# Optimization experiments

Hardware: AMD Instinct MI355X
Metric: run time of the kernel (lower is better)

The kernel has to match this reference:

```python
"""One post-norm DeepNorm hybrid decoder layer with parallel head groups.

The mixing width is split into two head groups that read the same input x:
  group A: causal sliding-window (128) grouped-query attention with learned
           per-head attention sinks, computed in banded 128-query blocks;
  group B: DSA-style sparse attention. A lightweight indexer scores every
           causal key, I[t,s] = sum_h w[t,h] * relu(q_idx[t,h] . k_idx[s]).
           Each query keeps the top min(256, L/4) keys, gathers them and
           attends to them with shared-key/value (MQA) attention.
Each group's output is multiplied by a SiLU gate path of the group's width.
The gated outputs are concatenated and passed through one output projection.
The layer output is LayerNorm(alpha * x + y).

Inputs:
  x          (BATCH, SEQ, D_MODEL) float32
  positions  (BATCH, SEQ) int32
  per-layer parameters, each stacked over DEPTH.
Output:      (BATCH, SEQ, D_MODEL)
"""
import jax, jax.numpy as jnp
from jax import lax
import numpy as np

D_MODEL = 1024
BATCH = 2
SEQ = 8192
DEPTH = 1

HEAD_DIM = 64
D_MIX = D_MODEL
SWA_WIDTH = D_MIX // 2
SWA_Q_HEADS = SWA_WIDTH // HEAD_DIM
SWA_KV_HEADS = 2
SWA_GROUP = SWA_Q_HEADS // SWA_KV_HEADS
DSA_WIDTH = D_MIX - SWA_WIDTH
DSA_Q_HEADS = DSA_WIDTH // HEAD_DIM
IDX_HEADS = 4
IDX_DIM = 64
WINDOW = 128
BLOCK = 128
TOPK_MAX = 256
ROPE_THETA = 10000.0
LN_EPS = 1e-5
ALPHA = (2.0 * DEPTH) ** 0.25
BETA = (8.0 * DEPTH) ** -0.25
COLUMN_SIZES = (
    SWA_Q_HEADS * HEAD_DIM,
    SWA_KV_HEADS * HEAD_DIM,
    SWA_KV_HEADS * HEAD_DIM,
    SWA_WIDTH,
    DSA_Q_HEADS * HEAD_DIM,
    HEAD_DIM,
    HEAD_DIM,
    DSA_WIDTH,
    IDX_HEADS * IDX_DIM,
    IDX_DIM,
    IDX_HEADS,
)
VALUE_COLUMNS = (2, 6)
N_COLS = sum(COLUMN_SIZES)


def rope(x, pos):
    d = x.shape[-1]
    inv = ROPE_THETA ** (-jnp.arange(0, d, 2, dtype=jnp.float32) / d)
    ang = pos.astype(jnp.float32)[:, :, None, None] * inv
    cos, sin = jnp.cos(ang), jnp.sin(ang)
    x1, x2 = jnp.split(x.astype(jnp.float32), 2, axis=-1)
    return jnp.concatenate([x1 * cos - x2 * sin, x2 * cos + x1 * sin], axis=-1).astype(x.dtype)


def layer_norm(x, g, b):
    xf = x.astype(jnp.float32)
    mu = jnp.mean(xf, axis=-1, keepdims=True)
    var = jnp.mean(jnp.square(xf - mu), axis=-1, keepdims=True)
    y = (xf - mu) * lax.rsqrt(var + LN_EPS) * g.astype(jnp.float32) + b.astype(jnp.float32)
    return y.astype(x.dtype)


def sliding_window_sink_attention(q, k, v, sinks):
    b, s, _, d = q.shape
    nb = s // BLOCK
    qb = q.reshape(b, nb, BLOCK, SWA_KV_HEADS, SWA_GROUP, d)

    def with_prev(t):
        t = t.reshape(b, nb, BLOCK, SWA_KV_HEADS, d)
        prev = jnp.pad(t[:, :-1], ((0, 0), (1, 0), (0, 0), (0, 0), (0, 0)))
        return jnp.concatenate([prev, t], axis=2)

    kk, vv = with_prev(k), with_prev(v)
    logits = jnp.einsum('bnqgrd,bnkgd->bngrqk', qb, kk).astype(jnp.float32) * (d ** -0.5)
    blk = jnp.arange(nb)[:, None, None]
    qpos = blk * BLOCK + jnp.arange(BLOCK)[None, :, None]
    kpos = (blk - 1) * BLOCK + jnp.arange(2 * BLOCK)[None, None, :]
    rel = qpos - kpos
    mask = (rel >= 0) & (rel < WINDOW) & (kpos >= 0)
    logits = jnp.where(mask[None, :, None, None], logits, -jnp.inf)
    sink = jnp.broadcast_to(
        sinks.astype(jnp.float32).reshape(SWA_KV_HEADS, SWA_GROUP)[None, None, :, :, None, None],
        logits.shape[:-1] + (1,))
    probs = jax.nn.softmax(jnp.concatenate([logits, sink], axis=-1), axis=-1)[..., :-1]
    out = jnp.einsum('bngrqk,bnkgd->bnqgrd', probs.astype(v.dtype), vv)
    return out.reshape(b, s, SWA_Q_HEADS * d)


def dsa_sparse_attention(q, k, v, q_idx, k_idx, w_idx):
    b, s, h, d = q.shape
    n_sel = min(TOPK_MAX, s // 4)
    nb = s // BLOCK
    key_pos = jnp.arange(s)

    def to_blocks(t):
        return jnp.moveaxis(t.reshape((b, nb, BLOCK) + t.shape[2:]), 1, 0)

    def one_block(args):
        qb, qib, wb, tpos = args
        rel = jax.nn.relu(jnp.einsum('bqhd,bsd->bqhs', qib, k_idx).astype(jnp.float32))
        score = jnp.einsum('bqhs,bqh->bqs', rel, wb.astype(jnp.float32))
        causal = key_pos[None, :] <= tpos[:, None]
        score = jnp.where(causal[None], score, -jnp.inf)
        _, idx = lax.top_k(score, n_sel)
        k_sel = jax.vmap(lambda kk, ii: kk[ii])(k, idx)
        v_sel = jax.vmap(lambda vv, ii: vv[ii])(v, idx)
        logits = jnp.einsum('bqhd,bqkd->bhqk', qb, k_sel).astype(jnp.float32) * (d ** -0.5)
        valid = idx <= tpos[None, :, None]
        logits = jnp.where(valid[:, None], logits, -jnp.inf)
        p = jax.nn.softmax(logits, axis=-1).astype(v.dtype)
        return jnp.einsum('bhqk,bqkd->bqhd', p, v_sel)

    qpos = jnp.arange(s).reshape(nb, BLOCK)
    out = lax.map(one_block, (to_blocks(q), to_blocks(q_idx), to_blocks(w_idx), qpos))
    return jnp.moveaxis(out, 0, 1).reshape(b, s, h * d)


def hybrid_layer(x, positions, w_in, b_in, sinks, w_out, b_out, ln_gain, ln_bias):
    b, s, _ = x.shape
    hcat = jnp.einsum('bsd,dc->bsc', x, w_in) + b_in
    splits = np.cumsum(COLUMN_SIZES)[:-1].tolist()
    aq, ak, av, ag, bq, bk, bv, bg, iq, ik, iw = jnp.split(hcat, splits, axis=-1)
    aq = rope(aq.reshape(b, s, SWA_Q_HEADS, HEAD_DIM), positions)
    ak = rope(ak.reshape(b, s, SWA_KV_HEADS, HEAD_DIM), positions)
    av = av.reshape(b, s, SWA_KV_HEADS, HEAD_DIM)
    a_out = sliding_window_sink_attention(aq, ak, av, sinks) * jax.nn.silu(ag)
    bq = rope(bq.reshape(b, s, DSA_Q_HEADS, HEAD_DIM), positions)
    bk = rope(bk.reshape(b, s, 1, HEAD_DIM), positions)[:, :, 0]
    iq = rope(iq.reshape(b, s, IDX_HEADS, IDX_DIM), positions)
    ik = rope(ik.reshape(b, s, 1, IDX_DIM), positions)[:, :, 0]
    iw = iw * (IDX_HEADS ** -0.5 * IDX_DIM ** -0.5)
    b_mix = dsa_sparse_attention(bq, bk, bv, iq, ik, iw) * jax.nn.silu(bg)
    y = jnp.einsum('bsc,cd->bsd', jnp.concatenate([a_out, b_mix], axis=-1), w_out) + b_out
    return layer_norm(ALPHA * x + y, ln_gain, ln_bias)


def setup_inputs(seed: int = 0) -> dict:
    key = jax.random.key(seed)
    ks = jax.random.split(key, 9)
    x = jax.random.normal(ks[0], (BATCH, SEQ, D_MODEL), jnp.float32)
    positions = jnp.broadcast_to(jnp.arange(SEQ, dtype=jnp.int32), (BATCH, SEQ))
    col_scale = jnp.concatenate([
        jnp.full((n,), BETA if i in VALUE_COLUMNS else 1.0, jnp.float32)
        for i, n in enumerate(COLUMN_SIZES)])
    w_in = jax.random.normal(ks[1], (DEPTH, D_MODEL, N_COLS), jnp.float32) * (D_MODEL ** -0.5) * col_scale
    b_in = 0.02 * jax.random.normal(ks[2], (DEPTH, N_COLS), jnp.float32)
    swa_sinks = jax.random.normal(ks[3], (DEPTH, SWA_Q_HEADS), jnp.float32)
    w_out = jax.random.normal(ks[4], (DEPTH, D_MIX, D_MODEL), jnp.float32) * (D_MIX ** -0.5) * BETA
    b_out = 0.02 * jax.random.normal(ks[5], (DEPTH, D_MODEL), jnp.float32)
    ln_gain = 1.0 + 0.02 * jax.random.normal(ks[6], (DEPTH, D_MODEL), jnp.float32)
    ln_bias = 0.02 * jax.random.normal(ks[7], (DEPTH, D_MODEL), jnp.float32)
    return {"x": x, "positions": positions, "w_in": w_in, "b_in": b_in,
            "swa_sinks": swa_sinks, "w_out": w_out, "b_out": b_out,
            "ln_gain": ln_gain, "ln_bias": ln_bias}


def reference(x, positions, w_in, b_in, swa_sinks, w_out, b_out, ln_gain, ln_bias):
    h = x
    for layer in range(DEPTH):
        h = hybrid_layer(h, positions, w_in[layer], b_in[layer], swa_sinks[layer],
                         w_out[layer], b_out[layer], ln_gain[layer], ln_bias[layer])
    return h
```

## Files before the change

kernel.hip:

```cpp
#include <hip/hip_runtime.h>
#include <hip/hip_cooperative_groups.h>
#include <cstdio>
#include <cstdint>
namespace cg = cooperative_groups;
namespace pg8 {
#define PG8_LAS __attribute__((address_space(3)))
typedef unsigned short bf16_t;
typedef short bf16x8 __attribute__((ext_vector_type(8)));
typedef float f32x4 __attribute__((ext_vector_type(4)));
typedef unsigned u32x4 __attribute__((ext_vector_type(4)));
constexpr int BM = 256, BK = 64, HALF = 128, HTB = HALF * BK * 2  , STAGE_BYTES = 8 * HTB, NXCD = 8, WGM = 8;

__host__ __device__ __forceinline__ int lds_byte(int r, int c) { const int st = (r >> 4) * 2 + (c >> 5), rr = r & 15, cc = c & 31, ob = rr * 64 + cc * 2; return st * 1024 + (ob ^ (((ob >> 9) & 1) << 5)); }
__host__ __device__ __forceinline__ void stage_rc(int b, int& R, int& C) { const int st = b / 1024, sb = b % 1024, swz = sb ^ (((sb >> 9) & 1) << 5); R = (st >> 1) * 16 + swz / 64; C = (st & 1) * 32 + (swz % 64) / 2; }
__host__ __device__ __forceinline__ int perm32(int rho) { const int n = rho >> 4, i = rho & 15; return 8 * (i >> 2) + 4 * n + (i & 3); }

struct Unit { int pm, pn; };
struct Gemm { const bf16_t* A; const bf16_t* Bt; int M, N, K; };

struct StaticOrder {
    int nM, nN, nwg, G, c;
    __host__ __device__ void init(int M, int N, int G_, int c_) { nM = M / BM; nN = N / BM; nwg = nM * nN; G = G_; c = c_; }
    __host__ __device__ bool next(int i, Unit& u) const {
        const long L = (long)i * G + c; if (L >= nwg) return false;
// ... 76 lines not shown
            PG8_WAIT_V(8); PG8_WAIT_L(0); PG8_BAR; PG8_MMA(0, 0, At, B0); PG8_MMA(0, 1, At, B1); PG8_BAR; PG8_SCHED;
            PG8_LDA(At, 1, 1); PG8_STAGE(PG8_SB(1, 0), b3, voffB); PG8_STAGE(PG8_SB(1, 1), b3 + hstep, voffB); PG8_STAGE(PG8_SA(1, 0), a3, voffA);
            PG8_WAIT_V(8); PG8_WAIT_L(0); PG8_BAR; PG8_MMA(1, 0, At, B0); PG8_MMA(1, 1, At, B1); PG8_BAR; PG8_SCHED;
            } else {
            PG8_LDB(B0, 0, 0); PG8_SCHED; PG8_LDA(At, 0, 0); PG8_STAGE(PG8_SA(1, 1), a1 + hstep, voffA);
            PG8_WAIT_L(8); PG8_BAR; PG8_WAIT_L(0); PG8_MMA(0, 0, At, B0); PG8_BAR; PG8_SCHED;
            PG8_LDB(B1, 0, 1); PG8_STAGE(PG8_SB(0, 0), b2, voffB);
            PG8_BAR; PG8_WAIT_L(0); PG8_MMA(0, 1, At, B1); PG8_BAR;
            PG8_LDA(At, 0, 1); PG8_STAGE(PG8_SA(0, 0), a2, voffA);
            PG8_BAR; PG8_WAIT_L(0); PG8_MMA(1, 0, At, B0); PG8_BAR; PG8_SCHED;
            PG8_STAGE(PG8_SB(0, 1), b2 + hstep, voffB);
            PG8_WAIT_V(6); PG8_BAR; PG8_MMA(1, 1, At, B1); PG8_BAR;
            PG8_LDB(B0, 1, 0); PG8_SCHED; PG8_LDA(At, 1, 0); PG8_STAGE(PG8_SA(0, 1), a2 + hstep, voffA);
            PG8_WAIT_L(8); PG8_BAR; PG8_WAIT_L(0); PG8_MMA(0, 0, At, B0); PG8_BAR; PG8_SCHED;
            PG8_LDB(B1, 1, 1); PG8_STAGE(PG8_SB(1, 0), b3, voffB);
            PG8_BAR; PG8_WAIT_L(0); PG8_MMA(0, 1, At, B1); PG8_BAR;
            PG8_LDA(At, 1, 1); PG8_STAGE(PG8_SA(1, 0), a3, voffA);
            PG8_BAR; PG8_WAIT_L(0); PG8_MMA(1, 0, At, B0); PG8_BAR; PG8_SCHED;
            PG8_STAGE(PG8_SB(1, 1), b3 + hstep, voffB);
            PG8_WAIT_V(6); PG8_BAR; PG8_MMA(1, 1, At, B1); PG8_BAR;
            }
        }
        if constexpr (ALIGN_EPI) { if (wr == 0) PG8_BAR; }
        if constexpr (!Epi::AFTER_DRAIN) { E(acc, cur, wr, wc, fr, fq); S.done(cur); }
        if (!has_next) break;
#pragma unroll
        for (int a = 0; a < 2; ++a)
#pragma unroll
            for (int b = 0; b < 2; ++b)
#pragma unroll
                for (int m = 0; m < 4; ++m)
#pragma unroll
                    for (int n = 0; n < 2; ++n) acc[a][b][m][n] = (f32x4){0.f, 0.f, 0.f, 0.f};
        cur = nxt; cA = nA; cB = nB; ++ui;
        if constexpr (ALIGN_EPI) { if (wr == 1) PG8_BAR; }
    }
    PG8_WAIT_V(0);
    if constexpr (!ALIGN_EPI) { if (wr == 0) PG8_BAR; }
    PG8_BAR;
    if constexpr (Epi::AFTER_DRAIN) { E.fused(acc, cur, wr, wc, fr, fq, lds, wid, lane); S.done(cur); }
#undef PG8_SA
#undef PG8_SB
#undef PG8_STAGE
#undef PG8_LDA
#undef PG8_LDB
#undef PG8_MMA
#undef PG8_WAIT_V
#undef PG8_WAIT_L
#undef PG8_BAR
#undef PG8_SCHED
}
}
#define LAS __attribute__((address_space(3)))
typedef unsigned short bf16_t;
typedef short bf16x8 __attribute__((ext_vector_type(8)));
typedef short s16x4 __attribute__((ext_vector_type(4)));
typedef float f32x4 __attribute__((ext_vector_type(4)));
typedef float f32x2 __attribute__((ext_vector_type(2)));
typedef float f32x16 __attribute__((ext_vector_type(16)));
typedef unsigned u32x4 __attribute__((ext_vector_type(4)));
typedef unsigned u32x2 __attribute__((ext_vector_type(2)));
using pg8::cvt_pk_bf16;

constexpr int SEQ = 8192, NB = 2, M = NB * SEQ, DM = 1024, NCOL = 2756, NPAD = 2816, HP = 2752;
constexpr int C_AQ = 0, C_AK = 512, C_AV = 640, C_AG = 768, C_BQ = 1280, C_BK = 1792, C_BV = 1856, C_BG = 1920, C_IQ = 2432, C_IK = 2688, C_IW = 2752;
constexpr float LOG2E = 1.4426950408889634f, QSCALE = 0.125f * LOG2E, LN_EPS = 1e-5f;
constexpr float ALPHA = 1.189207115002721f;
constexpr size_t MiB = 1u << 20;
constexpr size_t WS_CTL = 0, WS_BTIN = 2 * MiB, WS_BTOUT = 8 * MiB, WS_CS = 10 * MiB, WS_IW = 14 * MiB, WS_NSEL = 15 * MiB, WS_SEL = 16 * MiB,
                 WS_XN = 24 * MiB, WS_H = 56 * MiB, WS_MIX = 142 * MiB, WS_YPRE = 174 * MiB, WS_END = 238 * MiB;
constexpr int LDS_BYTES = 147456;
constexpr int NTHREADS = 512, NWAVES = 8;
#define MFMA32(a, b, c) __builtin_amdgcn_mfma_f32_32x32x16_bf16((a), (b), (c), 0, 0, 0)
#define LDSWAIT() asm volatile("s_waitcnt lgkmcnt(0)" ::: "memory")

__device__ __forceinline__ int crow(int i, int h) { return (i & 3) + 8 * (i >> 2) + 4 * h; }
__device__ __forceinline__ int swap45(int c) { return (c & ~48) | ((c & 16) << 1) | ((c & 32) >> 1); }
__device__ __forceinline__ float bf2f(unsigned short b) { return __uint_as_float((unsigned)b << 16); }
__device__ __forceinline__ bf16x8 ldg16(const bf16_t* p) { return *(const bf16x8*)p; }
__device__ __forceinline__ bf16x8 pack8(const f32x16& x, int s) {
  u32x4 p; p.x = cvt_pk_bf16(x[8 * s + 0], x[8 * s + 1]); p.y = cvt_pk_bf16(x[8 * s + 2], x[8 * s + 3]); p.z = cvt_pk_bf16(x[8 * s + 4], x[8 * s + 5]); p.w = cvt_pk_bf16(x[8 * s + 6], x[8 * s + 7]);
  return __builtin_bit_cast(bf16x8, p);
}
__device__ __forceinline__ s16x4 tr_read(LAS unsigned char* p) { return __builtin_amdgcn_ds_read_tr16_b64_v4i16((LAS s16x4*)p); }

struct Args { const float* x; const int* pos; const float* w_in; const float* b_in; const float* sinks; const float* w_out; const float* b_out; const float* ln_g; const float* ln_b;
              float* out; unsigned char* ws; };

__device__ __forceinline__ void p0_transpose_item(const float* W, int N, bf16_t* WT, bool perm, LAS float* scr, int item, int nblk, int lane) {
  const int kb = item / nblk, nb = item % nblk, k0 = 64 * kb, n0 = 32 * nb;
  const int nn = n0 + (lane & 31);
#pragma unroll 8
  for (int i = 0; i < 32; ++i) { const int kk = 2 * i + (lane >> 5); scr[kk * 33 + (lane & 31)] = nn < N ? W[(size_t)(k0 + kk) * N + nn] : 0.f; }
  LDSWAIT();
  const int c = lane & 7;
#pragma unroll
  for (int j = 0; j < 4; ++j) { const int n = (lane >> 3) + 8 * j; const LAS float* s = scr + (8 * c) * 33 + n;
    u32x4 o; o.x = cvt_pk_bf16(s[0 * 33], s[1 * 33]); o.y = cvt_pk_bf16(s[2 * 33], s[3 * 33]); o.z = cvt_pk_bf16(s[4 * 33], s[5 * 33]); o.w = cvt_pk_bf16(s[6 * 33], s[7 * 33]);
    const int grow = perm ? swap45(n0 + n) : (n0 + n);
    *(u32x4*)(WT + (size_t)grow * 1024 + k0 + 8 * c) = o; }
  LDSWAIT();
}
__device__ __forceinline__ void p0_prologue(const Args& a, LAS unsigned char* lds) {
  const int tid = threadIdx.x, lane = tid & 63, wid = tid >> 6;
  const int gw = blockIdx.x * NWAVES + wid, NGW = gridDim.x * NWAVES;
  LAS float* scr = (LAS float*)(lds + wid * 16384);
  bf16_t* BTIN = (bf16_t*)(a.ws + WS_BTIN); bf16_t* BTOUT = (bf16_t*)(a.ws + WS_BTOUT);
  constexpr int NBI = NPAD / 32, I_IN = 16 * NBI, I_OUT = 16 * 32;
  for (int it = gw; it < I_IN + I_OUT; it += NGW) {
    if (it < I_IN) p0_transpose_item(a.w_in, NCOL, BTIN, true, scr, it, NBI, lane);
    else p0_transpose_item(a.w_out, DM, BTOUT, false, scr, it - I_IN, 32, lane);
  }
  const int gt = blockIdx.x * NTHREADS + tid, NGT = gridDim.x * NTHREADS;
  bf16_t* XN = (bf16_t*)(a.ws + WS_XN);
  for (int i = gt; i < M * DM / 8; i += NGT) {
    const f32x4 v0 = *(const f32x4*)(a.x + (size_t)i * 8), v1 = *(const f32x4*)(a.x + (size_t)i * 8 + 4);
    u32x4 o; o.x = cvt_pk_bf16(v0[0], v0[1]); o.y = cvt_pk_bf16(v0[2], v0[3]); o.z = cvt_pk_bf16(v1[0], v1[1]); o.w = cvt_pk_bf16(v1[2], v1[3]);
    *(u32x4*)(XN + (size_t)i * 8) = o;
  }
  f32x2* CS = (f32x2*)(a.ws + WS_CS);
  for (int i = gt; i < M * 32; i += NGT) {
    const int row = i >> 5, j = i & 31;
    const float inv = exp2f(-(float)j * (13.287712379549449f / 32.0f));
    const float ang = (float)a.pos[row] * inv;
    CS[i] = (f32x2){cosf(ang), sinf(ang)};
  }
}

struct EpiInProj {
  static constexpr bool PERM = false, AFTER_DRAIN = false;
  bf16_t* H; float* IW; const float* bias; const f32x2* CS;
  __device__ __forceinline__ void operator()(const f32x4 (&acc)[2][2][4][2], const pg8::Unit& u, int wr, int wc, int fr, int fq) const {
    const int row0 = u.pm * 256 + wr * 64 + fr;
    const int dloc = 16 * (wc & 1) + 4 * fq;
#pragma unroll
    for (int bj = 0; bj < 2; ++bj) {
      const int G = 4 * u.pn + 2 * bj + (wc >> 1);
      if (G >= 44) continue;
      const int col1 = 64 * G + dloc;
      if (G == 43) {
        if (dloc == 0) {
          const f32x4 b1 = *(const f32x4*)(bias + col1);
#pragma unroll
          for (int ai = 0; ai < 2; ++ai)
#pragma unroll
            for (int m = 0; m < 4; ++m) { const int row = row0 + 128 * ai + 16 * m; *(f32x4*)(IW + (size_t)row * 4) = (acc[ai][bj][m][0] + b1) * 0.0625f; }
        }
        continue;
      }
      const f32x4 b1 = *(const f32x4*)(bias + col1), b2 = *(const f32x4*)(bias + col1 + 32);
      const bool rope = (G < 10) || (G >= 20 && G < 29) || (G >= 38);
      const bool silu = (G >= 12 && G < 20) || (G >= 30 && G < 38);
      const float sc = ((G < 8) || (G >= 20 && G < 28)) ? QSCALE : 1.0f;
#pragma unroll
      for (int ai = 0; ai < 2; ++ai)
#pragma unroll
        for (int m = 0; m < 4; ++m) {
          const int row = row0 + 128 * ai + 16 * m;
          f32x4 v1 = acc[ai][bj][m][0] + b1, v2 = acc[ai][bj][m][1] + b2;
          if (rope) {
            const f32x4 cs0 = *(const f32x4*)((const float*)CS + ((size_t)row * 32 + dloc) * 2), cs1 = *(const f32x4*)((const float*)CS + ((size_t)row * 32 + dloc) * 2 + 4);
            const f32x4 c = {cs0[0], cs0[2], cs1[0], cs1[2]}, s = {cs0[1], cs0[3], cs1[1], cs1[3]};
            const f32x4 o1 = v1 * c - v2 * s, o2 = v2 * c + v1 * s;
            v1 = o1 * sc; v2 = o2 * sc;
          } else if (silu) {
#pragma unroll
// ... 25 lines not shown
__device__ __forceinline__ void swa_unit(LAS unsigned char* lds, int u, const bf16_t* H, const float* sinks, bf16_t* MIX) {
  const int tid = threadIdx.x, lane = tid & 63, wid = __builtin_amdgcn_readfirstlane(tid >> 6), r = lane & 31, h = lane >> 5;
  const int g = u & 1, qb = (u >> 1) & 127, b = u >> 8;
  const size_t rowbase = (size_t)b * SEQ;
  const int t00 = qb * 64, kbase = t00 - 128;
  for (int i = tid; i < 192 * 8; i += NTHREADS) {
    const int kl = i >> 3, piece = i & 7, key = kbase + kl;
    u32x4 v = {0u, 0u, 0u, 0u};
    if (key >= 0) v = *(const u32x4*)(H + (rowbase + key) * HP + C_AV + g * 64 + piece * 8);
    *(LAS u32x4*)(lds + kl * 128 + piece * 16) = v;
  }
  __syncthreads();
  const int r4 = wid & 3, sub = wid >> 2, hq = g * 4 + r4, t0 = t00 + 32 * sub;
  bf16x8 Bq[4];
#pragma unroll
  for (int ks = 0; ks < 4; ++ks) Bq[ks] = ldg16(H + (rowbase + t0 + r) * HP + C_AQ + hq * 64 + 16 * ks + 8 * h);
  f32x16 S[5];
#pragma unroll
  for (int tl = 0; tl < 5; ++tl) {
    const int key = t0 - 128 + 32 * tl + r, kc = key < 0 ? 0 : key;
    f32x16 acc;
#pragma unroll
    for (int i = 0; i < 16; ++i) acc[i] = 0.f;
#pragma unroll
    for (int ks = 0; ks < 4; ++ks) { const bf16x8 A = ldg16(H + (rowbase + kc) * HP + C_AK + g * 64 + 16 * ks + 8 * h); acc = MFMA32(A, Bq[ks], acc); }
    S[tl] = acc;
  }
  const float sk = sinks[hq] * LOG2E;
  float mx = sk;
#pragma unroll
  for (int tl = 0; tl < 5; ++tl)
#pragma unroll
    for (int i = 0; i < 16; ++i) {
      const int rel = r + 128 - 32 * tl - crow(i, h), key = t0 + r - rel;
      const bool valid = rel >= 0 && rel < 128 && key >= 0;
      S[tl][i] = valid ? S[tl][i] : -INFINITY;
      mx = fmaxf(mx, S[tl][i]);
    }
  mx = fmaxf(mx, __shfl_xor(mx, 32));
  float sum = 0.f;
#pragma unroll
  for (int tl = 0; tl < 5; ++tl)
#pragma unroll
    for (int i = 0; i < 16; ++i) { const float p = exp2f(S[tl][i] - mx); S[tl][i] = p; sum += p; }
  sum += __shfl_xor(sum, 32);
  sum += exp2f(sk - mx);
  const float rs = 1.0f / sum;
  f32x16 O[2];
#pragma unroll
  for (int dt = 0; dt < 2; ++dt)
#pragma unroll
    for (int i = 0; i < 16; ++i) O[dt][i] = 0.f;
  const int i16 = lane & 15, q4 = i16 >> 2, p4 = i16 & 3, g16 = (lane >> 4) & 1;
  LAS unsigned char* vb = lds + (32 * sub + 4 * h + q4) * 128 + (16 * g16 + 4 * p4) * 2;
#pragma unroll
  for (int tl = 0; tl < 5; ++tl)
#pragma unroll
    for (int s = 0; s < 2; ++s) {
      const bf16x8 P = pack8(S[tl], s);
#pragma unroll
      for (int dt = 0; dt < 2; ++dt) {
        LAS unsigned char* p = vb + (32 * tl + 16 * s) * 128 + dt * 64;
        const s16x4 lo = tr_read(p), hi = tr_read(p + 8 * 128);
        const bf16x8 A2 = __builtin_shufflevector(lo, hi, 0, 1, 2, 3, 4, 5, 6, 7);
        O[dt] = MFMA32(A2, P, O[dt]);
      }
    }
  const size_t row = rowbase + t0 + r;
#pragma unroll
  for (int dt = 0; dt < 2; ++dt)
#pragma unroll
    for (int g4 = 0; g4 < 4; ++g4) {
      const int d = 32 * dt + 8 * g4 + 4 * h;
      const u32x2 gt = *(const u32x2*)(H + row * HP + C_AG + hq * 64 + d);
      const float o0 = O[dt][4 * g4 + 0] * rs * __uint_as_float(gt.x << 16), o1 = O[dt][4 * g4 + 1] * rs * __uint_as_float(gt.x & 0xffff0000u);
      const float o2 = O[dt][4 * g4 + 2] * rs * __uint_as_float(gt.y << 16), o3 = O[dt][4 * g4 + 3] * rs * __uint_as_float(gt.y & 0xffff0000u);
      u32x2 w; w.x = cvt_pk_bf16(o0, o1); w.y = cvt_pk_bf16(o2, o3);
      *(u32x2*)(MIX + row * DM + hq * 64 + d) = w;
    }
  __syncthreads();
}

constexpr int LC = 768, L_SCR = 98304, L_HIST = 135168, L_CNT = 143360, L_TAU = 143488, L_WL = 143616, L_UNIT = 144128, L_BAR = 144256;
__device__ __forceinline__ void select_compact(LAS unsigned* L, unsigned n, LAS unsigned* hist, unsigned limit, LAS unsigned* cntp, LAS unsigned* taup, int lane) {
  unsigned prefix = 0u, mask = 0u, kk = 256u;
  for (int p = 0; p < 4; ++p) {
    const int shift = 24 - 8 * p;
    *(LAS u32x4*)(hist + 4 * lane) = (u32x4){0u, 0u, 0u, 0u};
    LDSWAIT();
    for (unsigned i = lane; i < n; i += 64) { const unsigned e = L[i]; if ((e & mask) == prefix) __hip_atomic_fetch_add(hist + ((e >> shift) & 255u), 1u, __ATOMIC_RELAXED, __HIP_MEMORY_SCOPE_WORKGROUP); }
    LDSWAIT();
    const u32x4 hb = *(LAS u32x4*)(hist + 4 * lane);
    const unsigned s4 = hb.x + hb.y + hb.z + hb.w;
    unsigned incl = s4;
#pragma unroll
    for (int o = 1; o < 64; o <<= 1) { const unsigned t = __shfl_down(incl, o); if (lane + o < 64) incl += t; }
    unsigned run = incl - s4;
    bool found = false; unsigned Bl = 0u, abl = 0u, bcl = 0u;
#pragma unroll
    for (int bb = 3; bb >= 0; --bb) { const unsigned c = hb[bb]; if (!found && run < kk && run + c >= kk) { found = true; Bl = 4u * lane + bb; abl = run; bcl = c; } run += c; }
    const unsigned long long fm = __ballot(found);
    const int src = __ffsll((long long)fm) - 1;
    const unsigned B = __shfl(Bl, src), above = __shfl(abl, src), bc = __shfl(bcl, src);
    prefix |= B << shift; mask |= 255u << shift;
    const unsigned kept = (256u - kk) + above + bc;
    kk -= above;
    if (kept <= limit) break;
  }
  unsigned off = 0u;
  for (unsigned base = 0; base < n; base += 64) {
    const unsigned i = base + lane; const unsigned e = (i < n) ? L[i] : 0u; const bool keep = (i < n) && (e >= prefix);
    const unsigned long long km = __ballot(keep);
    const unsigned pos = off + (unsigned)__popcll(km & ((1ull << lane) - 1ull));
    if (keep) L[pos] = e;
    off += (unsigned)__popcll(km);
  }
  if (lane == 0) { *cntp = off; *taup = prefix ? prefix - 1u : 0u; }
  LDSWAIT();
}

__device__ __forceinline__ void indexer_unit(LAS unsigned char* lds, int u, const bf16_t* H, const float* IW, unsigned short* SEL, int* NSEL) {
  const int tid = threadIdx.x, lane = tid & 63, wid = __builtin_amdgcn_readfirstlane(tid >> 6), r = lane & 31, h = lane >> 5;
  const int b = u & 1, qblk = 255 - (u >> 1);
  LAS unsigned* lists = (LAS unsigned*)lds;
  LAS unsigned* scr = (LAS unsigned*)(lds + L_SCR + wid * 4608);
  LAS unsigned* hist = (LAS unsigned*)(lds + L_HIST + wid * 1024);
  LAS unsigned* cnt = (LAS unsigned*)(lds + L_CNT);
  LAS unsigned* tau = (LAS unsigned*)(lds + L_TAU);
  LAS float* wl = (LAS float*)(lds + L_WL);
  const int q0 = qblk * 32; const size_t rowbase = (size_t)b * SEQ;
  if (tid < 32) { cnt[tid] = 0u; tau[tid] = 0u; *(LAS f32x4*)(wl + tid * 4) = *(const f32x4*)(IW + (rowbase + q0 + tid) * 4); }
  bf16x8 Aq[4][4];
#pragma unroll
  for (int rt = 0; rt < 4; ++rt)
#pragma unroll
    for (int ks = 0; ks < 4; ++ks) Aq[rt][ks] = ldg16(H + (rowbase + q0 + 8 * rt + (r >> 2)) * HP + C_IQ + (r & 3) * 64 + 16 * ks + 8 * h);
  __syncthreads();
  const int nch = (q0 + 32 + 255) >> 8;
  unsigned mytau = 0u; const int myq = lane & 31, mykh = lane >> 5;
  for (int c = 0; c < nch; ++c) {
    const int kt0 = c * 256 + wid * 32;
    if (kt0 <= q0 + 31) {
      bf16x8 Bk[4];
#pragma unroll
      for (int ks = 0; ks < 4; ++ks) Bk[ks] = ldg16(H + (rowbase + kt0 + r) * HP + C_IK + 16 * ks + 8 * h);
      const int key = kt0 + r;
#pragma unroll
      for (int rt = 0; rt < 4; ++rt) {
        f32x16 acc;
#pragma unroll
        for (int i = 0; i < 16; ++i) acc[i] = 0.f;
#pragma unroll
        for (int ks = 0; ks < 4; ++ks) acc = MFMA32(Aq[rt][ks], Bk[ks], acc);
#pragma unroll
        for (int g = 0; g < 4; ++g) {
          const int ql = 8 * rt + 2 * g + h;
          const f32x4 w = *(LAS f32x4*)(wl + ql * 4);
          const float s = w[0] * fmaxf(acc[4 * g], 0.f) + w[1] * fmaxf(acc[4 * g + 1], 0.f) + w[2] * fmaxf(acc[4 * g + 2], 0.f) + w[3] * fmaxf(acc[4 * g + 3], 0.f);
          unsigned ub = __float_as_uint(s); ub = (ub & 0x7fffffffu) ? ub : 0u;
          const unsigned ord = ub ^ ((unsigned)((int)ub >> 31) | 0x80000000u);
          unsigned enc = (ord & 0xffffe000u) | (unsigned)(8191 - key);
          if (key > q0 + ql) enc = 0u;
          scr[ql * 36 + r] = enc;
        }
      }
      LDSWAIT();
      u32x4 e[4];
#pragma unroll
      for (int i = 0; i < 4; ++i) e[i] = *(LAS u32x4*)(scr + myq * 36 + mykh * 16 + 4 * i);
      unsigned np = 0u;
#pragma unroll
      for (int i = 0; i < 4; ++i)
#pragma unroll
        for (int j = 0; j < 4; ++j) np += (e[i][j] > mytau) ? 1u : 0u;
      unsigned pos = 0u;
      if (np) pos = __hip_atomic_fetch_add(cnt + myq, np, __ATOMIC_RELAXED, __HIP_MEMORY_SCOPE_WORKGROUP);
      LAS unsigned* lp = lists + myq * LC;
#pragma unroll
      for (int i = 0; i < 4; ++i)
#pragma unroll
        for (int j = 0; j < 4; ++j) { const unsigned ev = e[i][j]; if (ev > mytau) { lp[pos] = ev; ++pos; } }
    }
    __syncthreads();
    const bool last = (c == nch - 1);
    for (int qq = wid; qq < 32; qq += 8) {
      const unsigned n = cnt[qq];
      if (last ? (n > 256u) : (n > (unsigned)(LC - 256))) select_compact(lists + qq * LC, n, hist, last ? 256u : 384u, cnt + qq, tau + qq, lane);
    }
    __syncthreads();
    mytau = tau[myq];
  }
  for (int qq = wid; qq < 32; qq += 8) {
    const unsigned n = cnt[qq]; const size_t row = rowbase + q0 + qq;
#pragma unroll
    for (int i = 0; i < 4; ++i) { const int sl = lane + 64 * i; SEL[row * 256 + sl] = (unsigned)sl < n ? (unsigned short)(8191u - (lists[qq * LC + sl] & 0x1fffu)) : (unsigned short)0; }
    if (lane == 0) NSEL[row] = (int)n;
  }
  __syncthreads();
}

__device__ __forceinline__ void sparse_attn_phase(LAS unsigned char* lds, const bf16_t* H, const unsigned short* SEL, const int* NSEL, bf16_t* MIX) {
  const int tid = threadIdx.x, lane = tid & 63, wid = __builtin_amdgcn_readfirstlane(tid >> 6), r = lane & 31, h = lane >> 5;
  const int gw = blockIdx.x * NWAVES + wid, NGW = gridDim.x * NWAVES;
  LAS unsigned char* vbuf = lds + wid * 8192;
  const int i16 = lane & 15, q4 = i16 >> 2, p4 = i16 & 3, g16 = (lane >> 4) & 1;
  const unsigned troff = (4 * h + q4) * 128 + (16 * g16 + 4 * p4) * 2;
  for (int row = gw; row < M; row += NGW) {
    const size_t rowbase = (size_t)(row >> 13) * SEQ;
    const int n = __builtin_amdgcn_readfirstlane(NSEL[row]);
    const int nt = (n + 31) >> 5;
    bf16x8 Bq[4];
#pragma unroll
    for (int ks = 0; ks < 4; ++ks) { bf16x8 v = ldg16(H + (size_t)row * HP + C_BQ + (r & 7) * 64 + 16 * ks + 8 * h); if (r >= 8) v = (bf16x8){0, 0, 0, 0, 0, 0, 0, 0}; Bq[ks] = v; }
    f32x16 O[2];
#pragma unroll
    for (int dt = 0; dt < 2; ++dt)
#pragma unroll
      for (int i = 0; i < 16; ++i) O[dt][i] = 0.f;
    float mx = -INFINITY, sum = 0.f;
    for (int tl = 0; tl < nt; ++tl) {
      LAS unsigned char* vb = vbuf + (tl & 1) * 4096;
      const int sl = 32 * tl + r; const int kidx = sl < n ? (int)SEL[(size_t)row * 256 + sl] : 0;
      bf16x8 A[4];
#pragma unroll
      for (int ks = 0; ks < 4; ++ks) A[ks] = ldg16(H + (rowbase + kidx) * HP + C_BK + 16 * ks + 8 * h);
      u32x4 vv[4];
#pragma unroll
      for (int i = 0; i < 4; ++i) {
        const int kl = (lane >> 3) + 8 * i, sv = 32 * tl + kl; const int kiv = sv < n ? (int)SEL[(size_t)row * 256 + sv] : 0;
        vv[i] = *(const u32x4*)(H + (rowbase + kiv) * HP + C_BV + (lane & 7) * 8);
      }
      f32x16 S;
#pragma unroll
      for (int i = 0; i < 16; ++i) S[i] = 0.f;
#pragma unroll
      for (int ks = 0; ks < 4; ++ks) S = MFMA32(A[ks], Bq[ks], S);
      float tm = -INFINITY;
#pragma unroll
      for (int i = 0; i < 16; ++i) { const bool valid = 32 * tl + crow(i, h) < n; S[i] = valid ? S[i] : -INFINITY; tm = fmaxf(tm, S[i]); }
      tm = fmaxf(tm, __shfl_xor(tm, 32));
      const float mn = fmaxf(mx, tm), corr = exp2f(mx - mn);
      mx = mn;
      float ps = 0.f;
#pragma unroll
      for (int i = 0; i < 16; ++i) { const float p = exp2f(S[i] - mn); S[i] = p; ps += p; }
      sum = sum * corr + ps;
#pragma unroll
      for (int dt = 0; dt < 2; ++dt)
#pragma unroll
        for (int i = 0; i < 16; ++i) O[dt][i] *= corr;
#pragma unroll
      for (int i = 0; i < 4; ++i) *(LAS u32x4*)(vb + ((lane >> 3) + 8 * i) * 128 + (lane & 7) * 16) = vv[i];
      LDSWAIT();
#pragma unroll
      for (int s = 0; s < 2; ++s) {
        const bf16x8 P = pack8(S, s);
#pragma unroll
        for (int dt = 0; dt < 2; ++dt) {
          LAS unsigned char* p = vb + troff + (16 * s) * 128 + dt * 64;
          const s16x4 lo = tr_read(p), hi = tr_read(p + 8 * 128);
          const bf16x8 A2 = __builtin_shufflevector(lo, hi, 0, 1, 2, 3, 4, 5, 6, 7);
          O[dt] = MFMA32(A2, P, O[dt]);
        }
      }
    }
    sum += __shfl_xor(sum, 32);
    const float rs = 1.0f / sum;
    if (r < 8) {
#pragma unroll
      for (int dt = 0; dt < 2; ++dt)
#pragma unroll
        for (int g4 = 0; g4 < 4; ++g4) {
          const int d = 32 * dt + 8 * g4 + 4 * h;
          const u32x2 gt = *(const u32x2*)(H + (size_t)row * HP + C_BG + r * 64 + d);
          const float o0 = O[dt][4 * g4 + 0] * rs * __uint_as_float(gt.x << 16), o1 = O[dt][4 * g4 + 1] * rs * __uint_as_float(gt.x & 0xffff0000u);
          const float o2 = O[dt][4 * g4 + 2] * rs * __uint_as_float(gt.y << 16), o3 = O[dt][4 * g4 + 3] * rs * __uint_as_float(gt.y & 0xffff0000u);
          u32x2 w; w.x = cvt_pk_bf16(o0, o1); w.y = cvt_pk_bf16(o2, o3);
          *(u32x2*)(MIX + (size_t)row * DM + 512 + r * 64 + d) = w;
        }
    }
    LDSWAIT();
  }
}

__device__ __forceinline__ float wave_sum(float v) {
#pragma unroll
  for (int o = 1; o < 64; o <<= 1) v += __shfl_xor(v, o);
  return v;
}
__device__ __forceinline__ void ln_phase(const float* Y, const float* g, const float* bta, float* out) {
  const int tid = threadIdx.x, lane = tid & 63, wid = tid >> 6;
  const int gw = blockIdx.x * NWAVES + wid, NGW = gridDim.x * NWAVES;
  f32x4 gv[4], bv[4];
#pragma unroll
  for (int j = 0; j < 4; ++j) { gv[j] = *(const f32x4*)(g + 4 * lane + 256 * j); bv[j] = *(const f32x4*)(bta + 4 * lane + 256 * j); }
  for (int row = gw; row < M; row += NGW) {
    const f32x4* yr = (const f32x4*)(Y + (size_t)row * DM) + lane;
    f32x4 v[4]; float s = 0.f;
#pragma unroll
    for (int j = 0; j < 4; ++j) { v[j] = yr[64 * j]; s += (v[j][0] + v[j][1]) + (v[j][2] + v[j][3]); }
    const float mean = wave_sum(s) * (1.f / DM); float s2 = 0.f;
#pragma unroll
    for (int j = 0; j < 4; ++j) { v[j] = v[j] - mean; s2 += (v[j][0] * v[j][0] + v[j][1] * v[j][1]) + (v[j][2] * v[j][2] + v[j][3] * v[j][3]); }
    const float rstd = 1.f / sqrtf(wave_sum(s2) * (1.f / DM) + LN_EPS);
    f32x4* o = (f32x4*)(out + (size_t)row * DM) + lane;
#pragma unroll
    for (int j = 0; j < 4; ++j) o[64 * j] = v[j] * rstd * gv[j] + bv[j];
  }
}

#define XB_TMO      128
#define XB_XCNT(j)  (256  + 64 * (j))
#define XB_XSUB(j)  (1280 + 64 * (j))
#define XB_XGEN(j)  (2304 + 64 * (j))
#define XB_TOP      3328
#define XB_TOPGEN   3392
#define XCD_BAR_WORDS 3456
#define XB_SPIN_CAP (1u << 18)

__device__ __forceinline__ unsigned xb_ld(unsigned* p)              { return __hip_atomic_load(p, __ATOMIC_RELAXED, __HIP_MEMORY_SCOPE_AGENT); }
__device__ __forceinline__ unsigned xb_add(unsigned* p, unsigned v) { return __hip_atomic_fetch_add(p, v, __ATOMIC_RELAXED, __HIP_MEMORY_SCOPE_AGENT); }
__device__ __forceinline__ unsigned xb_xcc_id() { return (unsigned)__builtin_amdgcn_s_getreg((3 << 11) | 20) & 0xFu; }
#define XB_SPIN(cond, bar) do { unsigned _sp = 0; while (cond) { __builtin_amdgcn_s_sleep(1); \
    if ((++_sp & 255u) == 0u) { if (xb_ld(&(bar)[XB_TMO])) break; if (_sp > XB_SPIN_CAP) { atomicAdd(&(bar)[XB_TMO], 1u); break; } } } } while (0)

struct XcdBarrier {
    unsigned* bar; unsigned x;
    volatile LAS unsigned* st;
};

__device__ __forceinline__ XcdBarrier xcd_barrier_post(unsigned* bar, volatile LAS unsigned* st) {
    XcdBarrier b; b.bar = bar; b.x = xb_xcc_id(); b.st = st;
    if (threadIdx.x == 0) (void)xb_add(&bar[XB_XCNT(b.x)], 1u);
    return b;
}
__device__ __forceinline__ void xcd_barrier_complete(unsigned* bar, unsigned x, unsigned& nloc, unsigned& nx) {
    const unsigned G = gridDim.x * gridDim.y * gridDim.z;
    unsigned sum, cnt, mine, sp = 0u;
    for (;;) {
        sum = 0u; cnt = 0u; mine = 0u;
#pragma unroll
        for (unsigned j = 0; j < 16; ++j) { const unsigned c = xb_ld(&bar[XB_XCNT(j)]); sum += c; cnt += (c > 0u) ? 1u : 0u; mine = (j == x) ? c : mine; }
        if (sum == G) break;
        __builtin_amdgcn_s_sleep(1);
        if ((++sp & 255u) == 0u) { if (xb_ld(&bar[XB_TMO])) break; if (sp > XB_SPIN_CAP) { atomicAdd(&bar[XB_TMO], 1u); break; } }
    }
    nloc = mine > 0u ? mine : 1u; nx = cnt > 0u ? cnt : 1u;
}

__device__ __forceinline__ void xcd_barrier(const XcdBarrier& b) {
    asm volatile("s_waitcnt vmcnt(0)" ::: "memory");
    __syncthreads();
    if (threadIdx.x == 0) {
        unsigned* bar = b.bar;
        __builtin_amdgcn_s_waitcnt(0);
        unsigned nloc = b.st[0], nx = b.st[1];
        if (nloc == 0u) { xcd_barrier_complete(bar, b.x, nloc, nx); b.st[0] = nloc; b.st[1] = nx; }
        const unsigned old = xb_add(&bar[XB_XSUB(b.x)], 1u);
        const unsigned gen = old / nloc;
        if (old + 1u == (gen + 1u) * nloc) {
            __builtin_amdgcn_fence(__ATOMIC_RELEASE, "agent");
            asm volatile("s_waitcnt vmcnt(0)" ::: "memory");
            const unsigned og = xb_add(&bar[XB_TOP], 1u);
            const unsigned tg = og / nx;
            if (og + 1u == (tg + 1u) * nx) xb_add(&bar[XB_TOPGEN], 1u);
// ... 101 lines not shown
```

Measured before the change: 869.6 us.

## Pipeline sparse-attention gathers, prefetch indexer keys, and restructure top-k radix select

The sparse attention loop now stages selected indices in LDS and double-buffers the gathered K/V rows, loading the next tile while the current one is computed. This hides gather latency. The indexer prefetches the next chunk's key fragments and stores raw float scores. Candidate filtering against the threshold uses a compare/bitmask path, and encoding happens only for survivors. The radix select now runs two byte passes with a compaction between them and vectorised histogram reads, and the threshold is kept as a float. The cost is higher register pressure and more complex selection logic, with some risk of tie-handling differences at the threshold.

```diff
diff --git a/kernel.hip b/kernel.hip
--- a/kernel.hip
+++ b/kernel.hip
@@ -182,6 +182,7 @@
   u32x4 p; p.x = cvt_pk_bf16(x[8 * s + 0], x[8 * s + 1]); p.y = cvt_pk_bf16(x[8 * s + 2], x[8 * s + 3]); p.z = cvt_pk_bf16(x[8 * s + 4], x[8 * s + 5]); p.w = cvt_pk_bf16(x[8 * s + 6], x[8 * s + 7]);
   return __builtin_bit_cast(bf16x8, p);
 }
+__device__ __forceinline__ float relu1(float x) { return __builtin_amdgcn_fmed3f(x, 0.f, __builtin_inff()); }
 __device__ __forceinline__ s16x4 tr_read(LAS unsigned char* p) { return __builtin_amdgcn_ds_read_tr16_b64_v4i16((LAS s16x4*)p); }
 
 struct Args { const float* x; const int* pos; const float* w_in; const float* b_in; const float* sinks; const float* w_out; const float* b_out; const float* ln_g; const float* ln_b;
@@ -373,13 +374,17 @@
 }
 
 constexpr int LC = 768, L_SCR = 98304, L_HIST = 135168, L_CNT = 143360, L_TAU = 143488, L_WL = 143616, L_UNIT = 144128, L_BAR = 144256;
-__device__ __forceinline__ void select_compact(LAS unsigned* L, unsigned n, LAS unsigned* hist, unsigned limit, LAS unsigned* cntp, LAS unsigned* taup, int lane) {
-  unsigned prefix = 0u, mask = 0u, kk = 256u;
-  for (int p = 0; p < 4; ++p) {
-    const int shift = 24 - 8 * p;
+__device__ __forceinline__ void radix_pass2(LAS unsigned* L, unsigned n, LAS unsigned* hist, int shift_hi, unsigned& prefix, unsigned& mask, unsigned& kk, unsigned& kept, int lane) {
+#pragma unroll 1
+  for (int p = 0; p < 2; ++p) {
+    const int shift = shift_hi - 8 * p;
     *(LAS u32x4*)(hist + 4 * lane) = (u32x4){0u, 0u, 0u, 0u};
     LDSWAIT();
-    for (unsigned i = lane; i < n; i += 64) { const unsigned e = L[i]; if ((e & mask) == prefix) __hip_atomic_fetch_add(hist + ((e >> shift) & 255u), 1u, __ATOMIC_RELAXED, __HIP_MEMORY_SCOPE_WORKGROUP); }
+    for (unsigned i = 4u * lane; i < n; i += 256u) {
+      const u32x4 e4 = *(LAS u32x4*)(L + i);
+#pragma unroll
+      for (int j = 0; j < 4; ++j) { const unsigned e = e4[j]; if (i + j < n && (e & mask) == prefix) __hip_atomic_fetch_add(hist + ((e >> shift) & 255u), 1u, __ATOMIC_RELAXED, __HIP_MEMORY_SCOPE_WORKGROUP); }
+    }
     LDSWAIT();
     const u32x4 hb = *(LAS u32x4*)(hist + 4 * lane);
     const unsigned s4 = hb.x + hb.y + hb.z + hb.w;
@@ -394,10 +399,11 @@
     const int src = __ffsll((long long)fm) - 1;
     const unsigned B = __shfl(Bl, src), above = __shfl(abl, src), bc = __shfl(bcl, src);
     prefix |= B << shift; mask |= 255u << shift;
-    const unsigned kept = (256u - kk) + above + bc;
+    kept = (256u - kk) + above + bc;
     kk -= above;
-    if (kept <= limit) break;
-  }
+  }
+}
+__device__ __forceinline__ unsigned compact_ge(LAS unsigned* L, unsigned n, unsigned prefix, int lane) {
   unsigned off = 0u;
   for (unsigned base = 0; base < n; base += 64) {
     const unsigned i = base + lane; const unsigned e = (i < n) ? L[i] : 0u; const bool keep = (i < n) && (e >= prefix);
@@ -406,7 +412,22 @@
     if (keep) L[pos] = e;
     off += (unsigned)__popcll(km);
   }
-  if (lane == 0) { *cntp = off; *taup = prefix ? prefix - 1u : 0u; }
+  LDSWAIT();
+  return off;
+}
+__device__ __forceinline__ void select_compact(LAS unsigned* L, unsigned n, LAS unsigned* hist, unsigned limit, LAS unsigned* cntp, LAS float* taup, int lane) {
+  unsigned prefix = 0u, mask = 0u, kk = 256u, kept = n;
+  radix_pass2(L, n, hist, 24, prefix, mask, kk, kept, lane);
+  unsigned n1 = compact_ge(L, n, prefix, lane);
+  if (n1 > limit) {
+    radix_pass2(L, n1, hist, 8, prefix, mask, kk, kept, lane);
+    n1 = compact_ge(L, n1, prefix, lane);
+  }
+  if (lane == 0) {
+    const unsigned p19 = prefix & 0xffffe000u;
+    const unsigned fb = (p19 & 0x80000000u) ? (p19 ^ 0x80000000u) : ~p19;
+    *cntp = n1; *taup = p19 ? __uint_as_float(fb) : -INFINITY;
+  }
   LDSWAIT();
 }
 
@@ -414,13 +435,13 @@
   const int tid = threadIdx.x, lane = tid & 63, wid = __builtin_amdgcn_readfirstlane(tid >> 6), r = lane & 31, h = lane >> 5;
   const int b = u & 1, qblk = 255 - (u >> 1);
   LAS unsigned* lists = (LAS unsigned*)lds;
-  LAS unsigned* scr = (LAS unsigned*)(lds + L_SCR + wid * 4608);
+  LAS float* scr = (LAS float*)(lds + L_SCR + wid * 4608);
   LAS unsigned* hist = (LAS unsigned*)(lds + L_HIST + wid * 1024);
   LAS unsigned* cnt = (LAS unsigned*)(lds + L_CNT);
-  LAS unsigned* tau = (LAS unsigned*)(lds + L_TAU);
+  LAS float* tau = (LAS float*)(lds + L_TAU);
   LAS float* wl = (LAS float*)(lds + L_WL);
   const int q0 = qblk * 32; const size_t rowbase = (size_t)b * SEQ;
-  if (tid < 32) { cnt[tid] = 0u; tau[tid] = 0u; *(LAS f32x4*)(wl + tid * 4) = *(const f32x4*)(IW + (rowbase + q0 + tid) * 4); }
+  if (tid < 32) { cnt[tid] = 0u; tau[tid] = -INFINITY; *(LAS f32x4*)(wl + tid * 4) = *(const f32x4*)(IW + (rowbase + q0 + tid) * 4); }
   bf16x8 Aq[4][4];
 #pragma unroll
   for (int rt = 0; rt < 4; ++rt)
@@ -428,14 +449,20 @@
     for (int ks = 0; ks < 4; ++ks) Aq[rt][ks] = ldg16(H + (rowbase + q0 + 8 * rt + (r >> 2)) * HP + C_IQ + (r & 3) * 64 + 16 * ks + 8 * h);
   __syncthreads();
   const int nch = (q0 + 32 + 255) >> 8;
-  unsigned mytau = 0u; const int myq = lane & 31, mykh = lane >> 5;
+  float mytau = -INFINITY; const int myq = lane & 31, mykh = lane >> 5;
+  bf16x8 Bk[4];
+#pragma unroll
+  for (int ks = 0; ks < 4; ++ks) Bk[ks] = ldg16(H + (rowbase + wid * 32 + r) * HP + C_IK + 16 * ks + 8 * h);
   for (int c = 0; c < nch; ++c) {
     const int kt0 = c * 256 + wid * 32;
+    bf16x8 Bn[4];
+#pragma unroll
+    for (int ks = 0; ks < 4; ++ks) Bn[ks] = Bk[ks];
+    if (c + 1 < nch) {
+#pragma unroll
+      for (int ks = 0; ks < 4; ++ks) Bn[ks] = ldg16(H + (rowbase + kt0 + 256 + r) * HP + C_IK + 16 * ks + 8 * h);
+    }
     if (kt0 <= q0 + 31) {
-      bf16x8 Bk[4];
-#pragma unroll
-      for (int ks = 0; ks < 4; ++ks) Bk[ks] = ldg16(H + (rowbase + kt0 + r) * HP + C_IK + 16 * ks + 8 * h);
-      const int key = kt0 + r;
 #pragma unroll
       for (int rt = 0; rt < 4; ++rt) {
         f32x16 acc;
@@ -447,30 +474,34 @@
         for (int g = 0; g < 4; ++g) {
           const int ql = 8 * rt + 2 * g + h;
           const f32x4 w = *(LAS f32x4*)(wl + ql * 4);
-          const float s = w[0] * fmaxf(acc[4 * g], 0.f) + w[1] * fmaxf(acc[4 * g + 1], 0.f) + w[2] * fmaxf(acc[4 * g + 2], 0.f) + w[3] * fmaxf(acc[4 * g + 3], 0.f);
-          unsigned ub = __float_as_uint(s); ub = (ub & 0x7fffffffu) ? ub : 0u;
-          const unsigned ord = ub ^ ((unsigned)((int)ub >> 31) | 0x80000000u);
-          unsigned enc = (ord & 0xffffe000u) | (unsigned)(8191 - key);
-          if (key > q0 + ql) enc = 0u;
-          scr[ql * 36 + r] = enc;
+          float s = w[0] * relu1(acc[4 * g]);
+          s = __builtin_fmaf(w[1], relu1(acc[4 * g + 1]), s); s = __builtin_fmaf(w[2], relu1(acc[4 * g + 2]), s); s = __builtin_fmaf(w[3], relu1(acc[4 * g + 3]), s);
+          scr[ql * 36 + r] = s;
         }
       }
       LDSWAIT();
-      u32x4 e[4];
-#pragma unroll
-      for (int i = 0; i < 4; ++i) e[i] = *(LAS u32x4*)(scr + myq * 36 + mykh * 16 + 4 * i);
-      unsigned np = 0u;
+      f32x4 e[4];
+#pragma unroll
+      for (int i = 0; i < 4; ++i) e[i] = *(LAS f32x4*)(scr + myq * 36 + mykh * 16 + 4 * i);
+      unsigned m = 0u;
 #pragma unroll
       for (int i = 0; i < 4; ++i)
 #pragma unroll
-        for (int j = 0; j < 4; ++j) np += (e[i][j] > mytau) ? 1u : 0u;
+        for (int j = 0; j < 4; ++j) asm volatile("v_cmp_ge_f32 vcc, %1, %2\n\tv_addc_co_u32 %0, vcc, %0, %0, vcc" : "+v"(m) : "v"(e[i][j]), "v"(mytau) : "vcc");
+      int nv = q0 + myq - (kt0 + 16 * mykh) + 1; nv = nv < 0 ? 0 : (nv > 16 ? 16 : nv);
+      m &= (0xffffu << (16 - nv)) & 0xffffu;
+      const unsigned np = (unsigned)__popc(m);
       unsigned pos = 0u;
       if (np) pos = __hip_atomic_fetch_add(cnt + myq, np, __ATOMIC_RELAXED, __HIP_MEMORY_SCOPE_WORKGROUP);
       LAS unsigned* lp = lists + myq * LC;
-#pragma unroll
-      for (int i = 0; i < 4; ++i)
-#pragma unroll
-        for (int j = 0; j < 4; ++j) { const unsigned ev = e[i][j]; if (ev > mytau) { lp[pos] = ev; ++pos; } }
+      while (m) {
+        const int bb = 31 - __clz((int)m); m ^= 1u << bb;
+        const int j = 15 - bb;
+        const float sv = scr[myq * 36 + mykh * 16 + j];
+        unsigned ub = __float_as_uint(sv); ub = (ub & 0x7fffffffu) ? ub : 0u;
+        const unsigned ord = ub ^ ((unsigned)((int)ub >> 31) | 0x80000000u);
+        lp[pos] = (ord & 0xffffe000u) | (unsigned)(8191 - (kt0 + 16 * mykh + j)); ++pos;
+      }
     }
     __syncthreads();
     const bool last = (c == nch - 1);
@@ -480,6 +511,8 @@
     }
     __syncthreads();
     mytau = tau[myq];
+#pragma unroll
+    for (int ks = 0; ks < 4; ++ks) Bk[ks] = Bn[ks];
   }
   for (int qq = wid; qq < 32; qq += 8) {
     const unsigned n = cnt[qq]; const size_t row = rowbase + q0 + qq;
@@ -494,12 +527,44 @@
   const int tid = threadIdx.x, lane = tid & 63, wid = __builtin_amdgcn_readfirstlane(tid >> 6), r = lane & 31, h = lane >> 5;
   const int gw = blockIdx.x * NWAVES + wid, NGW = gridDim.x * NWAVES;
   LAS unsigned char* vbuf = lds + wid * 8192;
+  LAS unsigned char* selb = lds + 65536 + wid * 512;
   const int i16 = lane & 15, q4 = i16 >> 2, p4 = i16 & 3, g16 = (lane >> 4) & 1;
   const unsigned troff = (4 * h + q4) * 128 + (16 * g16 + 4 * p4) * 2;
+  const bf16_t* Hk = H + C_BK + 8 * h;
+  const bf16_t* Hv = H + C_BV + (lane & 7) * 8;
+#define SP_LOAD(A, V, tl) do { \
+    const int kidx_ = (int)*(LAS unsigned short*)(selb + 2 * (32 * (tl) + r)); \
+    _Pragma("unroll") for (int ks = 0; ks < 4; ++ks) A[ks] = ldg16(Hk + (rowbase + kidx_) * HP + 16 * ks); \
+    _Pragma("unroll") for (int i = 0; i < 4; ++i) { const int kiv_ = (int)*(LAS unsigned short*)(selb + 2 * (32 * (tl) + (lane >> 3) + 8 * i)); \
+      V[i] = *(const u32x4*)(Hv + (rowbase + kiv_) * HP); } } while (0)
+#define SP_COMPUTE(A, V, tl) do { \
+    LAS unsigned char* vb = vbuf + ((tl) & 1) * 4096; \
+    f32x16 S; \
+    _Pragma("unroll") for (int i = 0; i < 16; ++i) S[i] = 0.f; \
+    _Pragma("unroll") for (int ks = 0; ks < 4; ++ks) S = MFMA32(A[ks], Bq[ks], S); \
+    _Pragma("unroll") for (int i = 0; i < 4; ++i) *(LAS u32x4*)(vb + ((lane >> 3) + 8 * i) * 128 + (lane & 7) * 16) = V[i]; \
+    float tm = -INFINITY; \
+    _Pragma("unroll") for (int i = 0; i < 16; ++i) { const bool valid = 32 * (tl) + crow(i, h) < n; S[i] = valid ? S[i] : -INFINITY; tm = fmaxf(tm, S[i]); } \
+    tm = fmaxf(tm, __shfl_xor(tm, 32)); \
+    const float mn = fmaxf(mx, tm), corr = exp2f(mx - mn); \
+    mx = mn; \
+    float ps = 0.f; \
+    _Pragma("unroll") for (int i = 0; i < 16; ++i) { const float p = exp2f(S[i] - mn); S[i] = p; ps += p; } \
+    sum = sum * corr + ps; \
+    _Pragma("unroll") for (int dt = 0; dt < 2; ++dt) _Pragma("unroll") for (int i = 0; i < 16; ++i) O[dt][i] *= corr; \
+    LDSWAIT(); \
+    _Pragma("unroll") for (int s = 0; s < 2; ++s) { \
+      const bf16x8 P = pack8(S, s); \
+      _Pragma("unroll") for (int dt = 0; dt < 2; ++dt) { \
+        LAS unsigned char* p = vb + troff + (16 * s) * 128 + dt * 64; \
+        const s16x4 lo = tr_read(p), hi = tr_read(p + 8 * 128); \
+        const bf16x8 A2 = __builtin_shufflevector(lo, hi, 0, 1, 2, 3, 4, 5, 6, 7); \
+        O[dt] = MFMA32(A2, P, O[dt]); } } } while (0)
   for (int row = gw; row < M; row += NGW) {
     const size_t rowbase = (size_t)(row >> 13) * SEQ;
     const int n = __builtin_amdgcn_readfirstlane(NSEL[row]);
     const int nt = (n + 31) >> 5;
+    *(LAS u32x2*)(selb + lane * 8) = *(const u32x2*)(SEL + (size_t)row * 256 + lane * 4);
     bf16x8 Bq[4];
 #pragma unroll
     for (int ks = 0; ks < 4; ++ks) { bf16x8 v = ldg16(H + (size_t)row * HP + C_BQ + (r & 7) * 64 + 16 * ks + 8 * h); if (r >= 8) v = (bf16x8){0, 0, 0, 0, 0, 0, 0, 0}; Bq[ks] = v; }
@@ -509,50 +574,15 @@
 #pragma unroll
       for (int i = 0; i < 16; ++i) O[dt][i] = 0.f;
     float mx = -INFINITY, sum = 0.f;
-    for (int tl = 0; tl < nt; ++tl) {
-      LAS unsigned char* vb = vbuf + (tl & 1) * 4096;
-      const int sl = 32 * tl + r; const int kidx = sl < n ? (int)SEL[(size_t)row * 256 + sl] : 0;
-      bf16x8 A[4];
-#pragma unroll
-      for (int ks = 0; ks < 4; ++ks) A[ks] = ldg16(H + (rowbase + kidx) * HP + C_BK + 16 * ks + 8 * h);
-      u32x4 vv[4];
-#pragma unroll
-      for (int i = 0; i < 4; ++i) {
-        const int kl = (lane >> 3) + 8 * i, sv = 32 * tl + kl; const int kiv = sv < n ? (int)SEL[(size_t)row * 256 + sv] : 0;
-        vv[i] = *(const u32x4*)(H + (rowbase + kiv) * HP + C_BV + (lane & 7) * 8);
-      }
-      f32x16 S;
-#pragma unroll
-      for (int i = 0; i < 16; ++i) S[i] = 0.f;
-#pragma unroll
-      for (int ks = 0; ks < 4; ++ks) S = MFMA32(A[ks], Bq[ks], S);
-      float tm = -INFINITY;
-#pragma unroll
-      for (int i = 0; i < 16; ++i) { const bool valid = 32 * tl + crow(i, h) < n; S[i] = valid ? S[i] : -INFINITY; tm = fmaxf(tm, S[i]); }
-      tm = fmaxf(tm, __shfl_xor(tm, 32));
-      const float mn = fmaxf(mx, tm), corr = exp2f(mx - mn);
-      mx = mn;
-      float ps = 0.f;
-#pragma unroll
-      for (int i = 0; i < 16; ++i) { const float p = exp2f(S[i] - mn); S[i] = p; ps += p; }
-      sum = sum * corr + ps;
-#pragma unroll
-      for (int dt = 0; dt < 2; ++dt)
-#pragma unroll
-        for (int i = 0; i < 16; ++i) O[dt][i] *= corr;
-#pragma unroll
-      for (int i = 0; i < 4; ++i) *(LAS u32x4*)(vb + ((lane >> 3) + 8 * i) * 128 + (lane & 7) * 16) = vv[i];
-      LDSWAIT();
-#pragma unroll
-      for (int s = 0; s < 2; ++s) {
-        const bf16x8 P = pack8(S, s);
-#pragma unroll
-        for (int dt = 0; dt < 2; ++dt) {
-          LAS unsigned char* p = vb + troff + (16 * s) * 128 + dt * 64;
-          const s16x4 lo = tr_read(p), hi = tr_read(p + 8 * 128);
-          const bf16x8 A2 = __builtin_shufflevector(lo, hi, 0, 1, 2, 3, 4, 5, 6, 7);
-          O[dt] = MFMA32(A2, P, O[dt]);
-        }
+    LDSWAIT();
+    bf16x8 A0[4], A1[4]; u32x4 V0[4], V1[4];
+    SP_LOAD(A0, V0, 0);
+    for (int tl = 0; tl < nt; tl += 2) {
+      if (tl + 1 < nt) SP_LOAD(A1, V1, tl + 1);
+      SP_COMPUTE(A0, V0, tl);
+      if (tl + 1 < nt) {
+        if (tl + 2 < nt) SP_LOAD(A0, V0, tl + 2);
+        SP_COMPUTE(A1, V1, tl + 1);
       }
     }
     sum += __shfl_xor(sum, 32);
@@ -572,6 +602,8 @@
     }
     LDSWAIT();
   }
+#undef SP_LOAD
+#undef SP_COMPUTE
 }
 
 __device__ __forceinline__ float wave_sum(float v) {
```

Measured after the change: 766.7 us. 1.13x faster.
